# Kernel optimization log

Measured on AMD Instinct MI355X. Metric: run time of the kernel, lower is better.

The kernel has to match this reference:

```python
import jax, jax.numpy as jnp
from jax import lax

D_MODEL = 1024
BATCH = 8
SEQ = 4096
DEPTH = 4

GRID_W = 64
CTX_LEN = 256
HEAD_DIM = 64
MIX_WIDTH = D_MODEL
CONV_WIDTH_A = D_MODEL // 4
RWKV_WIDTH = 3 * D_MODEL // 8
LRU_WIDTH = MIX_WIDTH - CONV_WIDTH_A - RWKV_WIDTH
RWKV_HEADS = RWKV_WIDTH // HEAD_DIM
LRU_BLOCKS = LRU_WIDTH // HEAD_DIM
W_LORA = 64
A_LORA = 64
G_LORA = 128
RWKV_COLS = 3 * RWKV_WIDTH + W_LORA + A_LORA + G_LORA
IN_COLS = 3 * CONV_WIDTH_A + RWKV_COLS + 2 * LRU_WIDTH
D_FF = 2816
LRU_C = 8.0
LRU_CONV = 4
NORM_EPS = 1e-6
GN_EPS = 64e-5


def rmsnorm(x, g):
    xf = x.astype(jnp.float32)
    y = xf * lax.rsqrt(jnp.mean(xf * xf, axis=-1, keepdims=True) + NORM_EPS)
    return (y * g.astype(jnp.float32)).astype(x.dtype)


def adaln(cvec, w, b):
    return jnp.split(jax.nn.silu(cvec) @ w + b, 9, axis=-1)


def modulate(h, shift, scale):
    return h * (1.0 + scale) + shift


def macaron_ffn(s, m, g, w_gu, w_down):
    h = modulate(rmsnorm(s, g), m[0], m[1])
    gate, up = jnp.split(h @ w_gu, 2, axis=-1)
    return s + 0.5 * m[2] * ((jax.nn.silu(gate) * up) @ w_down)


def shift_seq(u, o):
    if o == 0:
        return u
    t_len = u.shape[-2]
    pad = [(0, 0)] * u.ndim
    if o > 0:
        pad[-2] = (0, o)
        return jnp.pad(u, pad)[..., o:o + t_len, :]
    pad[-2] = (-o, 0)
    return jnp.pad(u, pad)[..., :t_len, :]


def dwconv(u, w, offsets):
    out = w[0] * shift_seq(u, offsets[0])
    for j in range(1, len(offsets)):
        out = out + w[j] * shift_seq(u, offsets[j])
    return out


def to_col_major(t, rows):
    b, s, ch = t.shape
    return t.reshape(b, rows, GRID_W, ch).transpose(0, 2, 1, 3).reshape(b, s, ch)


def from_col_major(t, rows):
    b, s, ch = t.shape
    return t.reshape(b, GRID_W, rows, ch).transpose(0, 2, 1, 3).reshape(b, s, ch)


def short_conv_mixer(p, conv_w, line_len):
    bg, cg, xin = jnp.split(p, 3, axis=-1)
    u = cg * xin
    b, t_len, ch = u.shape
    u = u.reshape(b, t_len // line_len, line_len, ch)
    y = dwconv(u, conv_w, (-1, 0, 1)).reshape(b, t_len, ch)
    return bg * y


def rwkv_scan(s0, r, w, k, v, kk, a, reverse):
    def step(s, inp):
        r_t, w_t, k_t, v_t, kk_t, a_t = inp
        sa = jnp.einsum('bhvk,bhk->bhv', s, -kk_t)
        s = (s * w_t[:, :, None, :] + sa[..., None] * (kk_t * a_t)[:, :, None, :]
             + v_t[..., None] * k_t[:, :, None, :])
        return s, jnp.einsum('bhvk,bhk->bhv', s, r_t)
    xs = tuple(jnp.moveaxis(t, 1, 0) for t in (r, w, k, v, kk, a))
    s_fin, y = lax.scan(step, s0, xs, reverse=reverse)
    return s_fin, jnp.moveaxis(y, 0, 1)


def rwkv_mixer(p, mu, w0, w2, a0, a2, g2, k_k, k_a, r_k, lnx_g, lnx_b, init):
    dt = p.dtype
    bsz, t_len, _ = p.shape
    R = RWKV_WIDTH
    p = p + mu[0] * (shift_seq(p, -1) - p) + mu[1] * (shift_seq(p, 1) - p)
    r, k, v, dw, da, dg = jnp.split(p, [R, 2 * R, 3 * R, 3 * R + W_LORA, 3 * R + W_LORA + A_LORA], axis=-1)

    def heads(t):
        return t.astype(jnp.float32).reshape(bsz, t_len, RWKV_HEADS, HEAD_DIM)

    g = jax.nn.sigmoid(dg) @ g2
    kk = heads(k * k_k)
    kk = kk * lax.rsqrt(jnp.sum(kk * kk, axis=-1, keepdims=True) + 1e-12)
    rh, vh = heads(r), heads(v)
    rk = r_k.astype(jnp.float32).reshape(RWKV_HEADS, HEAD_DIM)
    tw = jnp.tanh(dw)
    ys, bonuses, finals = [], [], []
    for d in range(2):
        w_log = -jax.nn.softplus(-(w0[d] + tw @ w2[d]).astype(jnp.float32)) - 0.5
        decay = jnp.exp(-jnp.exp(w_log))
        a = jax.nn.sigmoid(a0[d] + da @ a2[d])
        kd = heads(k * (1.0 + (a - 1.0) * k_a))
        s_fin, y = rwkv_scan(init[d], rh, heads(decay), kd, vh, kk, heads(a), reverse=(d == 1))
        ys.append(y)
        bonuses.append(jnp.sum(rh * kd * rk, axis=-1, keepdims=True) * vh)
        finals.append(s_fin)
    y_sum = ys[0] + ys[1]
    mean = jnp.mean(y_sum, axis=-1, keepdims=True)
    var = jnp.mean(jnp.square(y_sum - mean), axis=-1, keepdims=True)
    gn = ((y_sum - mean) * lax.rsqrt(var + GN_EPS)).reshape(bsz, t_len, R) * lnx_g + lnx_b
    out = (gn + (bonuses[0] + bonuses[1]).reshape(bsz, t_len, R)) * g
    return out.astype(dt), (finals[0], finals[1])


def block_diag(u, w):
    b, t_len, _ = u.shape
    ub = u.reshape(b, t_len, LRU_BLOCKS, HEAD_DIM)
    return jnp.einsum('btni,nij->btnj', ub, w).reshape(b, t_len, LRU_WIDTH)


def _lru_combine(e1, e2):
    a1, b1 = e1
    a2, b2 = e2
    return a1 * a2, a2 * b1 + b2


def rglru_mixer(p, conv_w, conv_b, w_r, b_r, w_i, b_i, lam, init):
    dt = p.dtype
    xr, gr = jnp.split(p, 2, axis=-1)
    hs, finals = [], []
    for d, offs in enumerate(((-3, -2, -1, 0), (0, 1, 2, 3))):
        u = dwconv(xr, conv_w[d], offs) + conv_b[d]
        rg = jax.nn.sigmoid(block_diag(u, w_r[d]) + b_r[d])
        ig = jax.nn.sigmoid(block_diag(u, w_i[d]) + b_i[d])
        log_a = -LRU_C * (jax.nn.softplus(-lam[d]) * rg).astype(jnp.float32)
        a = jnp.exp(log_a)
        bterm = jnp.sqrt(-jnp.expm1(2.0 * log_a)) * (ig * u).astype(jnp.float32)
        a_cum, h = lax.associative_scan(_lru_combine, (a, bterm), reverse=(d == 1), axis=1)
        h = h + a_cum * init[d][:, None, :]
        hs.append(h)
        finals.append(h[:, -1] if d == 0 else h[:, 0])
    out = jax.nn.gelu(gr) * (hs[0] + hs[1]).astype(dt)
    return out, (finals[0], finals[1])


def token_mixers(p, line_len, conv_a, rwkv_params, lru_params, rwkv_init, lru_init):
    pa, pb, pc = jnp.split(p, [3 * CONV_WIDTH_A, 3 * CONV_WIDTH_A + RWKV_COLS], axis=-1)
    ya = short_conv_mixer(pa, conv_a, line_len)
    yb, rwkv_fin = rwkv_mixer(pb, *rwkv_params, rwkv_init)
    yc, lru_fin = rglru_mixer(pc, *lru_params, lru_init)
    return jnp.concatenate([ya, yb, yc], axis=-1), rwkv_fin, lru_fin


def setup_inputs(seed: int = 0) -> dict:
    key = jax.random.key(seed)
    ks = iter(jax.random.split(key, 48))
    L, D, R, LW = DEPTH, D_MODEL, RWKV_WIDTH, LRU_WIDTH

    def nrm(shape, scale):
        return jax.random.normal(next(ks), shape, jnp.float32) * scale

    def uni(shape, lo, hi):
        return jax.random.uniform(next(ks), shape, jnp.float32, lo, hi)

    lam_a = uni((L, 2, LW), 0.9, 0.999)
    return {
        'x': nrm((BATCH, SEQ, D), 1.0),
        'c': nrm((BATCH, D), 1.0),
        'ctx': nrm((BATCH, CTX_LEN, D), 1.0),
        'c_ctx': nrm((D,), 1.0),
        'w_mod': nrm((L, D, 9 * D), 0.5 * D ** -0.5),
        'b_mod': nrm((L, 9 * D), 0.01),
        'g_ffn1': 1.0 + nrm((L, D), 0.05),
        'w_gu1': nrm((L, D, 2 * D_FF), D ** -0.5),
        'w_down1': nrm((L, D_FF, D), D_FF ** -0.5),
        'g_mix': 1.0 + nrm((L, D), 0.05),
        'w_in': nrm((L, D, IN_COLS), D ** -0.5),
        'conv_a': nrm((L, 3, CONV_WIDTH_A), 3 ** -0.5),
        'rwkv_mu': uni((L, 2, RWKV_COLS), 0.0, 0.5),
        'rwkv_w0': uni((L, 2, R), -4.0, 1.0),
        'rwkv_w2': nrm((L, 2, W_LORA, R), 0.5 * W_LORA ** -0.5),
        'rwkv_a0': nrm((L, 2, R), 0.5),
        'rwkv_a2': nrm((L, 2, A_LORA, R), 0.5 * A_LORA ** -0.5),
        'rwkv_g2': nrm((L, G_LORA, R), G_LORA ** -0.5),
        'rwkv_kk': 0.85 + nrm((L, R), 0.05),
        'rwkv_ka': 1.0 + nrm((L, R), 0.05),
        'rwkv_rk': nrm((L, R), 0.1),
        'rwkv_lnx_g': 1.0 + nrm((L, R), 0.05),
        'rwkv_lnx_b': nrm((L, R), 0.01),
        'lru_conv_w': nrm((L, 2, LRU_CONV, LW), LRU_CONV ** -0.5),
        'lru_conv_b': nrm((L, 2, LW), 0.01),
        'lru_w_r': nrm((L, 2, LRU_BLOCKS, HEAD_DIM, HEAD_DIM), HEAD_DIM ** -0.5),
        'lru_b_r': nrm((L, 2, LW), 0.01),
        'lru_w_i': nrm((L, 2, LRU_BLOCKS, HEAD_DIM, HEAD_DIM), HEAD_DIM ** -0.5),
        'lru_b_i': nrm((L, 2, LW), 0.01),
        'lru_lam': jnp.log(lam_a) - jnp.log1p(-lam_a),
        'w_out': nrm((L, MIX_WIDTH, D), MIX_WIDTH ** -0.5),
        'g_ffn2': 1.0 + nrm((L, D), 0.05),
        'w_gu2': nrm((L, D, 2 * D_FF), D ** -0.5),
        'w_down2': nrm((L, D_FF, D), D_FF ** -0.5),
        'g_final': 1.0 + nrm((D,), 0.05),
    }


def reference(x, c, ctx, c_ctx, w_mod, b_mod, g_ffn1, w_gu1, w_down1, g_mix, w_in, conv_a,
              rwkv_mu, rwkv_w0, rwkv_w2, rwkv_a0, rwkv_a2, rwkv_g2, rwkv_kk, rwkv_ka, rwkv_rk,
              rwkv_lnx_g, rwkv_lnx_b, lru_conv_w, lru_conv_b, lru_w_r, lru_b_r, lru_w_i, lru_b_i,
              lru_lam, w_out, g_ffn2, w_gu2, w_down2, g_final):
    bsz = x.shape[0]
    rows = x.shape[1] // GRID_W
    s_ctx = ctx
    for l in range(DEPTH):
        last = l == DEPTH - 1
        m_lat = [t[:, None, :] for t in adaln(c, w_mod[l], b_mod[l])]
        m_ctx = adaln(c_ctx, w_mod[l], b_mod[l])
        x = macaron_ffn(x, m_lat[0:3], g_ffn1[l], w_gu1[l], w_down1[l])
        s_ctx = macaron_ffn(s_ctx, m_ctx[0:3], g_ffn1[l], w_gu1[l], w_down1[l])
        p_ctx = modulate(rmsnorm(s_ctx, g_mix[l]), m_ctx[3], m_ctx[4]) @ w_in[l]
        p_lat = modulate(rmsnorm(x, g_mix[l]), m_lat[3], m_lat[4]) @ w_in[l]
        col_major = l % 2 == 1
        if col_major:
            p_lat = to_col_major(p_lat, rows)
        line_len = rows if col_major else GRID_W
        rwkv_p = (rwkv_mu[l], rwkv_w0[l], rwkv_w2[l], rwkv_a0[l], rwkv_a2[l], rwkv_g2[l],
                  rwkv_kk[l], rwkv_ka[l], rwkv_rk[l], rwkv_lnx_g[l], rwkv_lnx_b[l])
        lru_p = (lru_conv_w[l], lru_conv_b[l], lru_w_r[l], lru_b_r[l], lru_w_i[l], lru_b_i[l], lru_lam[l])
        rwkv_zero = jnp.zeros((bsz, RWKV_HEADS, HEAD_DIM, HEAD_DIM), jnp.float32)
        lru_zero = jnp.zeros((bsz, LRU_WIDTH), jnp.float32)
        y_ctx, rwkv_fin, lru_fin = token_mixers(p_ctx, s_ctx.shape[1], conv_a[l], rwkv_p, lru_p,
                                                (rwkv_zero, rwkv_zero), (lru_zero, lru_zero))
        y_lat, _, _ = token_mixers(p_lat, line_len, conv_a[l], rwkv_p, lru_p, rwkv_fin, lru_fin)
        if col_major:
            y_lat = from_col_major(y_lat, rows)
        x = x + m_lat[5] * (y_lat @ w_out[l])
        x = macaron_ffn(x, m_lat[6:9], g_ffn2[l], w_gu2[l], w_down2[l])
        if not last:
            s_ctx = s_ctx + m_ctx[5] * (y_ctx @ w_out[l])
            s_ctx = macaron_ffn(s_ctx, m_ctx[6:9], g_ffn2[l], w_gu2[l], w_down2[l])
    return rmsnorm(x, g_final)
```

## Files before the change

kernel.hip:

```cpp
#include <hip/hip_runtime.h>
#include <hip/hip_cooperative_groups.h>
#include <cstdio>
#include <cstdint>
namespace cg = cooperative_groups;
namespace pg8 {
#define PG8_LAS __attribute__((address_space(3)))
typedef unsigned short bf16_t;
typedef short bf16x8 __attribute__((ext_vector_type(8)));
typedef float f32x4 __attribute__((ext_vector_type(4)));
typedef unsigned u32x4 __attribute__((ext_vector_type(4)));
constexpr int BM = 256, BK = 64, HALF = 128, HTB = HALF * BK * 2  , STAGE_BYTES = 8 * HTB, NXCD = 8, WGM = 8;

__host__ __device__ __forceinline__ int lds_byte(int r, int c) { const int st = (r >> 4) * 2 + (c >> 5), rr = r & 15, cc = c & 31, ob = rr * 64 + cc * 2; return st * 1024 + (ob ^ (((ob >> 9) & 1) << 5)); }
__host__ __device__ __forceinline__ void stage_rc(int b, int& R, int& C) { const int st = b / 1024, sb = b % 1024, swz = sb ^ (((sb >> 9) & 1) << 5); R = (st >> 1) * 16 + swz / 64; C = (st & 1) * 32 + (swz % 64) / 2; }
__host__ __device__ __forceinline__ int perm32(int rho) { const int n = rho >> 4, i = rho & 15; return 8 * (i >> 2) + 4 * n + (i & 3); }

struct Unit { int pm, pn; };
struct Gemm { const bf16_t* A; const bf16_t* Bt; int M, N, K; };

struct StaticOrder {
    int nM, nN, nwg, G, c;
    __host__ __device__ void init(int M, int N, int G_, int c_) { nM = M / BM; nN = N / BM; nwg = nM * nN; G = G_; c = c_; }
    __host__ __device__ bool next(int i, Unit& u) const {
        const long L = (long)i * G + c; if (L >= nwg) return false;
// ... 371 lines not shown
    asm volatile("s_waitcnt lgkmcnt(0)" ::: "memory");
    const int c = lane & 7;
#pragma unroll
    for (int j = 0; j < 4; ++j) { const int n = (lane >> 3) + 8 * j; const LAS float* s = scr + (8 * c) * 33 + n;
        v4u o; o.x = pk2(s[0 * 33], s[1 * 33]); o.y = pk2(s[2 * 33], s[3 * 33]); o.z = pk2(s[4 * 33], s[5 * 33]); o.w = pk2(s[6 * 33], s[7 * 33]);
        *(v4u*)(WT + (size_t)(drow0 + n) * K + k0 + 8 * c) = o; }
    asm volatile("s_waitcnt lgkmcnt(0)" ::: "memory");
}
__device__ __forceinline__ int gu_drow(int n0) { return n0 < DFF ? 256 * (n0 >> 7) + (n0 & 127) : 256 * ((n0 - DFF) >> 7) + 128 + ((n0 - DFF) & 127); }
__device__ __forceinline__ void convert_phase(const int bx, const int G, CArgsP A, bf16* wtd, int l, LAS unsigned char* lds, int lane, int wave) {
    LAS float* scr = (LAS float*)(lds + wave * 16384);
    const int gw = bx * NWAVES + wave, NGW = G * NWAVES;
    constexpr int I_GU = (D / 64) * (2 * DFF / 32), I_DN = (DFF / 64) * (D / 32), I_IN = (D / 64) * (INC / 32), I_OUT = (D / 64) * (D / 32);
    constexpr int NITEMS = 2 * I_GU + 2 * I_DN + I_IN + I_OUT;
    for (int it = gw; it < NITEMS; it += NGW) {
        int r = it;
        if (r < I_GU) { const int nblk = 2 * DFF / 32, kb = r / nblk, n0 = (r % nblk) * 32; transpose_item(A->in[I_WGU1] + (size_t)l * D * 2 * DFF, D, 2 * DFF, wtd + WT_GU1, kb, n0, gu_drow(n0), scr, lane); continue; } r -= I_GU;
        if (r < I_GU) { const int nblk = 2 * DFF / 32, kb = r / nblk, n0 = (r % nblk) * 32; transpose_item(A->in[I_WGU2] + (size_t)l * D * 2 * DFF, D, 2 * DFF, wtd + WT_GU2, kb, n0, gu_drow(n0), scr, lane); continue; } r -= I_GU;
        if (r < I_DN) { const int nblk = D / 32, kb = r / nblk, n0 = (r % nblk) * 32; transpose_item(A->in[I_WDOWN1] + (size_t)l * DFF * D, DFF, D, wtd + WT_DOWN1, kb, n0, n0, scr, lane); continue; } r -= I_DN;
        if (r < I_DN) { const int nblk = D / 32, kb = r / nblk, n0 = (r % nblk) * 32; transpose_item(A->in[I_WDOWN2] + (size_t)l * DFF * D, DFF, D, wtd + WT_DOWN2, kb, n0, n0, scr, lane); continue; } r -= I_DN;
        if (r < I_IN) { const int nblk = INC / 32, kb = r / nblk, n0 = (r % nblk) * 32; transpose_item(A->in[I_WIN] + (size_t)l * D * INC, D, INC, wtd + WT_IN, kb, n0, n0, scr, lane); continue; } r -= I_IN;
        { const int nblk = D / 32, kb = r / nblk, n0 = (r % nblk) * 32; transpose_item(A->in[I_WOUT] + (size_t)l * D * D, D, D, wtd + WT_OUT, kb, n0, n0, scr, lane); }
    }
    for (int idx = (bx * NWAVES + wave) * 64 + lane; idx < LORA_N * LORA_K; idx += G * NTHR) {
        const int n = idx % LORA_N, k = idx / LORA_N, kind = n / 384, c = n - kind * 384;
        float v = 0.f;
        if (kind < 2) { if (k < 64) v = A->in[I_W2][((size_t)(l * 2 + kind) * 64 + k) * RW + c]; }
        else if (kind < 4) { if (k >= 64 && k < 128) v = A->in[I_A2][((size_t)(l * 2 + kind - 2) * 64 + (k - 64)) * RW + c]; }
        else if (kind == 4) { if (k >= 128) v = A->in[I_G2][((size_t)l * 128 + (k - 128)) * RW + c]; }
        wtd[WT_LORA + (size_t)n * LORA_K + k] = (bf16)f2bf(v);
    }
}

__device__ __forceinline__ void norm_phase(const int bx, const int G, const float* lat, const float* ctxp, const float* g, const float* mods_l, int ishift, int iscale, bf16* H, int nrows, int lane, int wave) {
    const int gw = bx * NWAVES + wave, NGW = G * NWAVES;
    for (int r0 = gw; r0 < nrows; r0 += 2 * NGW) {
        const int r1 = r0 + NGW < nrows ? r0 + NGW : r0;
        const float* xa = r0 < MLAT ? lat + (size_t)r0 * D : ctxp + (size_t)(r0 - MLAT) * D;
        const float* xb = r1 < MLAT ? lat + (size_t)r1 * D : ctxp + (size_t)(r1 - MLAT) * D;
        f32x4 va[4], vb[4]; float sa = 0.f, sb = 0.f;
#pragma unroll
        for (int j = 0; j < 4; ++j) { va[j] = *(const f32x4*)(xa + (lane + 64 * j) * 4); vb[j] = *(const f32x4*)(xb + (lane + 64 * j) * 4); }
#pragma unroll
        for (int j = 0; j < 4; ++j) { sa += (va[j].x * va[j].x + va[j].y * va[j].y) + (va[j].z * va[j].z + va[j].w * va[j].w); sb += (vb[j].x * vb[j].x + vb[j].y * vb[j].y) + (vb[j].z * vb[j].z + vb[j].w * vb[j].w); }
        sa = wave_sum(sa); sb = wave_sum(sb);
        const float rsa = rsqrtf(sa * (1.0f / D) + 1e-6f), rsb = rsqrtf(sb * (1.0f / D) + 1e-6f);
        const int ba = r0 < MLAT ? (r0 >> 12) : 8, bb = r1 < MLAT ? (r1 >> 12) : 8;
        const float* sha = mods_l + (size_t)ba * 9216 + ishift * 1024; const float* sca = mods_l + (size_t)ba * 9216 + iscale * 1024;
        const float* shb = mods_l + (size_t)bb * 9216 + ishift * 1024; const float* scb2 = mods_l + (size_t)bb * 9216 + iscale * 1024;
#pragma unroll
        for (int j = 0; j < 4; ++j) {
            const int col = (lane + 64 * j) * 4;
            const f32x4 gg = *(const f32x4*)(g + col);
            { const f32x4 s4 = *(const f32x4*)(sha + col), c4 = *(const f32x4*)(sca + col); const f32x4 h = (va[j] * rsa) * gg * (c4 + 1.0f) + s4;
              v2u o; o.x = pk2(h.x, h.y); o.y = pk2(h.z, h.w); *(v2u*)(H + (size_t)r0 * D + col) = o; }
            if (r1 != r0) { const f32x4 s4 = *(const f32x4*)(shb + col), c4 = *(const f32x4*)(scb2 + col); const f32x4 h = (vb[j] * rsb) * gg * (c4 + 1.0f) + s4;
              v2u o; o.x = pk2(h.x, h.y); o.y = pk2(h.z, h.w); *(v2u*)(H + (size_t)r1 * D + col) = o; }
        }
    }
}
__device__ __forceinline__ void final_norm_phase(const int bx, const int G, float* xo, const float* g, int lane, int wave) {
    const int gw = bx * NWAVES + wave, NGW = G * NWAVES;
    for (int r0 = gw; r0 < MLAT; r0 += 2 * NGW) {
        const int r1 = r0 + NGW < MLAT ? r0 + NGW : r0;
        float* xa = xo + (size_t)r0 * D; float* xb = xo + (size_t)r1 * D;
        f32x4 va[4], vb[4]; float sa = 0.f, sb = 0.f;
#pragma unroll
        for (int j = 0; j < 4; ++j) { va[j] = *(const f32x4*)(xa + (lane + 64 * j) * 4); vb[j] = *(const f32x4*)(xb + (lane + 64 * j) * 4); }
#pragma unroll
        for (int j = 0; j < 4; ++j) { sa += (va[j].x * va[j].x + va[j].y * va[j].y) + (va[j].z * va[j].z + va[j].w * va[j].w); sb += (vb[j].x * vb[j].x + vb[j].y * vb[j].y) + (vb[j].z * vb[j].z + vb[j].w * vb[j].w); }
        sa = wave_sum(sa); sb = wave_sum(sb);
        const float rsa = rsqrtf(sa * (1.0f / D) + 1e-6f), rsb = rsqrtf(sb * (1.0f / D) + 1e-6f);
#pragma unroll
        for (int j = 0; j < 4; ++j) { const int col = (lane + 64 * j) * 4; const f32x4 gg = *(const f32x4*)(g + col);
            *(f32x4*)(xa + col) = (va[j] * rsa) * gg; if (r1 != r0) *(f32x4*)(xb + col) = (vb[j] * rsb) * gg; }
    }
}

__device__ __forceinline__ void pre_item(int it, int& i, int& col) {
    if (it < 2304) { const int seg = it / 768, r = it - seg * 768; i = r / 48; col = seg * 384 + (r % 48) * 8; }
    else if (it < 2560) { const int r = it - 2304; i = (r & 127) >> 3; col = 1152 + (r >> 7) * 64 + (r & 7) * 8; }
    else { const int r = it - 2560; i = r >> 4; col = 1280 + (r & 15) * 8; }
}
__device__ __forceinline__ void pre_phase(const int bx, const int G, CArgsP A, const WS& W, int l, LAS unsigned char* lds, int tid, int lane, int wave) {
    LAS float* k_s = (LAS float*)lds;
    const int odd = l & 1;
    const float* mu0 = A->in[I_MU] + (size_t)l * 2 * RC; const float* mu1 = mu0 + RC;
    const float* kkp = A->in[I_KK] + l * RW;
    bf16* AP = (bf16*)((unsigned char*)W.H + HB_AP); bf16* KT = (bf16*)((unsigned char*)W.H + HB_KT);
    for (int tile = bx; tile < NB * (QLEN / 16); tile += G) {
        const int b = tile / (QLEN / 16), q0 = (tile % (QLEN / 16)) * 16;
        const int seq_lo = q0 < CTX ? 0 : CTX, seq_hi = q0 < CTX ? CTX : QLEN;
        for (int pass = 0; pass < 2; ++pass) {
            v4u rc[3], rp[3], rn[3];
#pragma unroll
            for (int u = 0; u < 3; ++u) { const int it0 = tid + NTHR * (pass * 3 + u), it = it0 < 16 * 176 ? it0 : 16 * 176 - 1;
                int i, col; pre_item(it, i, col); const int q = q0 + i;
                const int qp = q - 1 >= seq_lo ? q - 1 : q, qn = q + 1 < seq_hi ? q + 1 : q;
                rc[u] = *(const v4u*)(W.P + (size_t)row_of(b, q, odd) * INCP + PC_RW + col);
                rp[u] = *(const v4u*)(W.P + (size_t)row_of(b, qp, odd) * INCP + PC_RW + col);
                rn[u] = *(const v4u*)(W.P + (size_t)row_of(b, qn, odd) * INCP + PC_RW + col); }
#pragma unroll
            for (int u = 0; u < 3; ++u) { const int it0 = tid + NTHR * (pass * 3 + u);
                if (it0 < 16 * 176) {
                    int i, col; pre_item(it0, i, col); const int q = q0 + i;
                    const size_t pos = (size_t)b * QLEN + q;
                    float cur[8], prv[8], nxt[8], ps[8];
                    unpack8(rc[u], cur); unpack8(rp[u], prv); unpack8(rn[u], nxt);
                    const float mp = q - 1 >= seq_lo ? 1.f : 0.f, mn = q + 1 < seq_hi ? 1.f : 0.f;
#pragma unroll
                    for (int e = 0; e < 8; ++e) ps[e] = cur[e] + mu0[col + e] * (prv[e] * mp - cur[e]) + mu1[col + e] * (nxt[e] * mn - cur[e]);
                    if (col < 384) *(v4u*)(W.sc_r + pos * RW + col) = pack8(ps);
                    else if (col < 768) {
#pragma unroll
                        for (int e = 0; e < 8; ++e) k_s[i * 384 + col - 384 + e] = ps[e];
                        *(v4u*)(KT + pos * RW + (col - 384)) = pack8(ps); }
                    else if (col < 1152) *(v4u*)(W.sc_v + pos * RW + (col - 768)) = pack8(ps);
                    else if (col < 1216) {
#pragma unroll
                        for (int e = 0; e < 8; ++e) ps[e] = tanh_fast(ps[e]);
                        *(v4u*)(AP + pos * LORA_K + (col - 1152)) = pack8(ps); }
                    else if (col < 1280) *(v4u*)(AP + pos * LORA_K + 64 + (col - 1216)) = pack8(ps);
                    else {
#pragma unroll
                        for (int e = 0; e < 8; ++e) ps[e] = sigmoidf_(ps[e]);
                        *(v4u*)(AP + pos * LORA_K + 128 + (col - 1280)) = pack8(ps); }
                }
            }
        }
        __syncthreads();
        for (int it = wave * 8 + (lane >> 3); it < 96; it += 64) {
            const int i = it / 6, h = it % 6, c = h * 64 + (lane & 7) * 8;
            float kv[8]; float ss = 0.f;
#pragma unroll
            for (int e = 0; e < 8; ++e) { kv[e] = k_s[i * 384 + c + e] * kkp[c + e]; ss += kv[e] * kv[e]; }
            const float rn = rsqrtf(reduce8(ss) + 1e-12f);
#pragma unroll
            for (int e = 0; e < 8; ++e) kv[e] *= rn;
            *(v4u*)(W.sc_kk + ((size_t)b * QLEN + q0 + i) * RW + c) = pack8(kv);
        }
        __syncthreads();
    }
}

__device__ __forceinline__ int q_of_step(int n, int d) { return d == 0 ? n : (n < CTX ? CTX - 1 - n : QLEN + CTX - 1 - n); }
constexpr int RCH = 32, RNCH = QLEN / RCH;
__device__ __forceinline__ void rwkv_scan_phase(const WS& W, int l, int blk, LAS unsigned char* lds, int tid, int lane, int wave) {
    const int item = blk >> 1, half = blk & 1;
    const int b = item / 12, rem = item % 12, h = rem >> 1, d = rem & 1, odd = l & 1;
    LAS float* buf = (LAS float*)lds;
    LAS float* ybuf = buf + 2 * RCH * 384;
    const bf16* s_omw = W.scb + (size_t)(7 + d) * SC_ELEMS; const bf16* s_b = W.scb + (size_t)(5 + d) * SC_ELEMS; const bf16* s_kd = W.scb + (size_t)(3 + d) * SC_ELEMS;
    const int rg = lane >> 4, j = lane & 15, rlA = (wave & 3) * 8 + rg, rlB = rlA + 4, rowA = half * 32 + rlA, rowB = half * 32 + rlB;
    v4u pre[3];
#define RW_LOAD(c) do { _Pragma("unroll") for (int jj = 0; jj < 3; ++jj) { const int p = tid + NTHR * jj, i = p / 48, r48 = p % 48, vec = r48 >> 3, part = r48 & 7; \
        const int q = q_of_step((c) * RCH + i, d); const size_t pos = (size_t)b * QLEN + q; \
        const bf16* base = vec == 0 ? s_omw : vec == 1 ? s_b : vec == 2 ? s_kd : vec == 3 ? W.sc_kk : vec == 4 ? W.sc_r : W.sc_v; \
        pre[jj] = *(const v4u*)(base + pos * RW + h * 64 + part * 8); } } while (0)
#define RW_STORE(c) do { _Pragma("unroll") for (int jj = 0; jj < 3; ++jj) { const int p = tid + NTHR * jj, i = p / 48, r48 = p % 48, vec = r48 >> 3, part = r48 & 7; \
        float f[8]; unpack8(pre[jj], f); if (vec == 0) { _Pragma("unroll") for (int e = 0; e < 8; ++e) f[e] = 1.0f - f[e]; } \
        LAS float* dst = buf + (((c) & 1) * RCH + i) * 384 + vec * 64 + part * 8; \
        *(LAS f32x4*)dst = (f32x4){f[0], f[1], f[2], f[3]}; *(LAS f32x4*)(dst + 4) = (f32x4){f[4], f[5], f[6], f[7]}; } } while (0)
    f32x2 SA0 = (f32x2){0.f, 0.f}, SA1 = SA0, SB0 = SA0, SB1 = SA0;
    RW_LOAD(0); RW_STORE(0);
    __syncthreads();
    for (int c = 0; c < RNCH; ++c) {
        if (c + 1 < RNCH) RW_LOAD(c + 1);
        const LAS float* cur = buf + (c & 1) * RCH * 384;
        if (wave < 4) {
        float ykA, ykB, ypA[16], ypB[16];
#define RW_LD(X, i_) do { const int ii_ = (i_) < RCH ? (i_) : RCH - 1; const LAS f32x4* bp_ = (const LAS f32x4*)(cur + ii_ * 384 + j * 4); \
        X##w = bp_[0]; X##b = bp_[16]; X##d = bp_[32]; X##k = bp_[48]; X##r = bp_[64]; X##va = cur[ii_ * 384 + 320 + rowA]; X##vb = cur[ii_ * 384 + 320 + rowB]; } while (0)
#define RW_CP(X, s_) do { \
        const f32x2 k0_ = (f32x2){X##k.x, X##k.y}, k1_ = (f32x2){X##k.z, X##k.w}; \
        const f32x2 ta_ = SA0 * k0_ + SA1 * k1_, tb_ = SB0 * k0_ + SB1 * k1_; \
        const float saA_ = -reduce16(ta_.x + ta_.y), saB_ = -reduce16(tb_.x + tb_.y); \
        const f32x2 w0_ = (f32x2){X##w.x, X##w.y}, w1_ = (f32x2){X##w.z, X##w.w}, b0_ = (f32x2){X##b.x, X##b.y}, b1_ = (f32x2){X##b.z, X##b.w}, d0_ = (f32x2){X##d.x, X##d.y}, d1_ = (f32x2){X##d.z, X##d.w}; \
        const f32x2 va2_ = (f32x2){X##va, X##va}, vb2_ = (f32x2){X##vb, X##vb}, sa2_ = (f32x2){saA_, saA_}, sb2_ = (f32x2){saB_, saB_}; \
        SA0 = SA0 * w0_ + va2_ * d0_ + sa2_ * b0_; SA1 = SA1 * w1_ + va2_ * d1_ + sa2_ * b1_; \
        SB0 = SB0 * w0_ + vb2_ * d0_ + sb2_ * b0_; SB1 = SB1 * w1_ + vb2_ * d1_ + sb2_ * b1_; \
        const f32x2 r0_ = (f32x2){X##r.x, X##r.y}, r1_ = (f32x2){X##r.z, X##r.w}; \
        const f32x2 ya_ = SA0 * r0_ + SA1 * r1_, yb_ = SB0 * r0_ + SB1 * r1_; \
        ypA[s_] = ya_.x + ya_.y; ypB[s_] = yb_.x + yb_.y; } while (0)
        f32x4 Aw, Ab, Ad, Ak, Ar, Bw, Bb, Bd, Bk, Br; float Ava, Avb, Bva, Bvb;
        RW_LD(A, 0);
#pragma unroll 1
        for (int g = 0; g < 2; ++g) {
            ykA = 0.f; ykB = 0.f;
#pragma unroll
            for (int s2 = 0; s2 < 16; s2 += 2) {
                const int i = g * 16 + s2;
                RW_LD(B, i + 1);
                __builtin_amdgcn_sched_barrier(0);
                RW_CP(A, s2);
                __builtin_amdgcn_sched_barrier(0);
                RW_LD(A, i + 2);
                __builtin_amdgcn_sched_barrier(0);
                RW_CP(B, s2 + 1);
                __builtin_amdgcn_sched_barrier(0);
            }
            ykA = rscatter16(ypA, j); ykB = rscatter16(ypB, j);
            ybuf[(g * 16 + j) * 32 + rlA] = ykA; ybuf[(g * 16 + j) * 32 + rlB] = ykB;
        }
#undef RW_LD
#undef RW_CP
        }
        __syncthreads();
        if (tid < 256) {
            const int i = tid >> 3, r4 = (tid & 7) * 4;
            const int q = q_of_step(c * RCH + i, d);
            const f32x4 yv = *(const LAS f32x4*)(ybuf + i * 32 + r4);
            v2u o; o.x = pk2(yv.x, yv.y); o.y = pk2(yv.z, yv.w);
            *(v2u*)(W.P + (size_t)row_of(b, q, odd) * INCP + PC_Y + d * RW + h * 64 + half * 32 + r4) = o;
        }
        if (c + 1 < RNCH) RW_STORE(c + 1);
        __syncthreads();
    }
#undef RW_LOAD
#undef RW_STORE
}

__device__ __forceinline__ void lru_scan_phase(CArgsP A, const WS& W, int l, int idx, LAS unsigned char* lds, int tid, int lane, int wave) {
    const int b = idx / 6, n = idx % 6, odd = l & 1;
    LAS float* gs = (LAS float*)lds;
    LAS float* xs = gs;
    LAS float* us = gs + 4 * 4096;
    LAS bf16* ub = (LAS bf16*)(us + 2 * 4096);
    const int c = tid & 63;
    float cw[2][4], cb[2], sp[2];
#pragma unroll
    for (int dd = 0; dd < 2; ++dd) {
#pragma unroll
        for (int jj = 0; jj < 4; ++jj) cw[dd][jj] = A->in[I_LCW][((size_t)(l * 2 + dd) * 4 + jj) * LW + n * 64 + c];
        cb[dd] = A->in[I_LCB][(l * 2 + dd) * LW + n * 64 + c];
        sp[dd] = softplusf_(-A->in[I_LAM][(l * 2 + dd) * LW + n * 64 + c]);
    }
    const int g = wave >> 2, jcol = (wave & 3) * 16 + (lane & 15), quad = lane >> 4;
    pg8::bf16x8 bfrag[2][2]; float gbias[2];
#pragma unroll
    for (int dd = 0; dd < 2; ++dd) {
        const float* Wsrc = (g ? A->in[I_LWI] : A->in[I_LWR]) + ((size_t)((l * 2 + dd) * 6 + n) * 64) * 64 + jcol;
#pragma unroll
        for (int ks = 0; ks < 2; ++ks)
#pragma unroll
            for (int jj = 0; jj < 8; ++jj) bfrag[dd][ks][jj] = (short)f2bf(Wsrc[(size_t)(ks * 32 + quad * 8 + jj) * 64]);
        gbias[dd] = (g ? A->in[I_LBI] : A->in[I_LBR])[(l * 2 + dd) * LW + n * 64 + jcol];
    }
    float hstate = 0.f;
    v4u pre[2][2];
#define LRU_LOAD(ch) do { _Pragma("unroll") for (int dd = 0; dd < 2; ++dd) { const int n0 = (ch) * 64; const int qlo_ = dd == 0 ? n0 : q_of_step(n0, 1) - 63; const int qb_ = dd == 0 ? qlo_ - 3 : qlo_; \
        const int slo_ = qlo_ < CTX ? 0 : CTX, shi_ = qlo_ < CTX ? CTX : QLEN; \
        _Pragma("unroll") for (int jj = 0; jj < 2; ++jj) { const int p = tid + NTHR * jj; const int t = p >> 3, part = p & 7, q = qb_ + t; \
            pre[dd][jj] = (v4u){0u, 0u, 0u, 0u}; \
            if (t < 67 && q >= slo_ && q < shi_) pre[dd][jj] = *(const v4u*)(W.P + (size_t)row_of(b, q, odd) * INCP + PC_XR + n * 64 + part * 8); } } } while (0)
    LRU_LOAD(0);
    const int tid_o = tid, lane_o = lane;
    for (int ch = 0; ch < QLEN / 64; ++ch) {
        const int n0 = ch * 64;
        int tid = tid_o, lane = lane_o; asm volatile("" : "+v"(tid), "+v"(lane));
        const int c = tid & 63, jcol = (wave & 3) * 16 + (lane & 15), quad = lane >> 4;
#pragma unroll
        for (int dd = 0; dd < 2; ++dd)
#pragma unroll
            for (int jj = 0; jj < 2; ++jj) { const int p = tid + NTHR * jj; const int t = p >> 3, part = p & 7;
                if (t < 67) { float f[8]; unpack8(pre[dd][jj], f); LAS float* dst = xs + dd * 68 * 64 + t * 64 + part * 8;
                    *(LAS f32x4*)dst = (f32x4){f[0], f[1], f[2], f[3]}; *(LAS f32x4*)(dst + 4) = (f32x4){f[4], f[5], f[6], f[7]}; } }
        __syncthreads();
        if (ch + 1 < QLEN / 64) LRU_LOAD(ch + 1);
#pragma unroll
        for (int k = 0; k < 16; ++k) { const int dd = k >> 3, t = (tid >> 6) + 8 * (k & 7); const LAS float* x = xs + dd * 68 * 64;
            const float uv = cb[dd] + cw[dd][0] * x[t * 64 + c] + cw[dd][1] * x[(t + 1) * 64 + c] + cw[dd][2] * x[(t + 2) * 64 + c] + cw[dd][3] * x[(t + 3) * 64 + c];
            us[dd * 4096 + t * 64 + c] = uv; ub[dd * 64 * 72 + t * 72 + c] = (bf16)f2bf(uv); }
        __syncthreads();
#pragma unroll
        for (int dd = 0; dd < 2; ++dd)
#pragma unroll
            for (int rt = 0; rt < 4; ++rt) {
                pg8::f32x4 acc = {0.f, 0.f, 0.f, 0.f};
#pragma unroll
                for (int ks = 0; ks < 2; ++ks) {
                    const pg8::bf16x8 afrag = *(const LAS pg8::bf16x8*)(ub + dd * 64 * 72 + (rt * 16 + (lane & 15)) * 72 + ks * 32 + quad * 8);
                    acc = __builtin_amdgcn_mfma_f32_16x16x32_bf16(afrag, bfrag[dd][ks], acc, 0, 0, 0);
                }
#pragma unroll
                for (int jj = 0; jj < 4; ++jj) gs[((dd * 2 + g) * 64 + rt * 16 + quad * 4 + jj) * 64 + jcol] = sigmoidf_(acc[jj] + gbias[dd]);
            }
        __syncthreads();
#pragma unroll
        for (int k = 0; k < 16; ++k) { const int dd = k >> 3, t = (tid >> 6) + 8 * (k & 7);
            LAS float* ga = gs + (dd * 2) * 4096 + t * 64 + c; LAS float* gb = ga + 4096;
            const float rgv = *ga, igv = *gb, u = us[dd * 4096 + t * 64 + c];
            const float log_a = -8.0f * sp[dd] * rgv;
            const float a = __expf(log_a);
            const float bt = __builtin_amdgcn_sqrtf(fmaxf(1.0f - a * a, 0.f)) * (igv * u);
            *ga = a; *gb = bt; }
        __syncthreads();
        if (wave < 2) {
            const int dd = wave; const int qlo = dd == 0 ? n0 : q_of_step(n0, 1) - 63;
            const LAS float* ga = gs + (dd * 2) * 4096 + lane;
#pragma unroll 8
            for (int s = 0; s < 64; ++s) { const int t = dd == 0 ? s : 63 - s;
                hstate = ga[t * 64] * hstate + ga[4096 + t * 64];
                W.H[(size_t)row_of(b, qlo + t, odd) * D + dd * LW + n * 64 + lane] = (bf16)f2bf(hstate); }
        }
        __syncthreads();
    }
#undef LRU_LOAD
}

__device__ __forceinline__ void post_phase(const int bx, const int G, CArgsP A, const WS& W, int l, LAS unsigned char* lds, int tid, int lane, int wave) {
    LAS float* hs = (LAS float*)lds;
    const int odd = l & 1;
    const float* cwa = A->in[I_CONVA] + (size_t)l * 3 * 256;
    const float* rk = A->in[I_RK] + l * RW; const float* lng = A->in[I_LNG] + l * RW; const float* lnb = A->in[I_LNB] + l * RW;
    bf16* Y = W.H;
    for (int tile = bx; tile < NB * (QLEN / 16); tile += G) {
        const int b = tile / (QLEN / 16), q0 = (tile % (QLEN / 16)) * 16;
        for (int it = tid; it < 16 * 48; it += NTHR) { const int i = it / 48, col = (it % 48) * 8; const size_t row = row_of(b, q0 + i, odd);
            float h0[8], h1[8]; unpack8(*(const v4u*)(W.H + row * D + col), h0); unpack8(*(const v4u*)(W.H + row * D + LW + col), h1);
#pragma unroll
            for (int e = 0; e < 8; ++e) hs[i * 384 + col + e] = h0[e] + h1[e]; }
        __syncthreads();
        v4u grv[2];
#pragma unroll
        for (int u = 0; u < 2; ++u) { const int it0 = tid + NTHR * u, it = it0 < 16 * 48 ? it0 : 16 * 48 - 1; const int i = it / 48, col = (it % 48) * 8;
            grv[u] = *(const v4u*)(W.P + (size_t)row_of(b, q0 + i, odd) * INCP + PC_GR + col); }
        {   const int it = tid, i = it >> 5, col = (it & 31) * 8, q = q0 + i;
            int lo, hi; if (q < CTX) { lo = 0; hi = CTX; } else { lo = CTX + ((q - CTX) & ~63); hi = lo + 64; }
            const size_t row = row_of(b, q, odd), rp = row_of(b, q - 1 >= lo ? q - 1 : q, odd), rn = row_of(b, q + 1 < hi ? q + 1 : q, odd);
            const float mp = q - 1 >= lo ? 1.f : 0.f, mn = q + 1 < hi ? 1.f : 0.f;
            const v4u l0 = *(const v4u*)(W.P + row * INCP + PC_BG + col), l1 = *(const v4u*)(W.P + row * INCP + PC_CG + col), l2 = *(const v4u*)(W.P + row * INCP + PC_XIN + col);
            const v4u l3 = *(const v4u*)(W.P + rp * INCP + PC_CG + col), l4 = *(const v4u*)(W.P + rp * INCP + PC_XIN + col);
            const v4u l5 = *(const v4u*)(W.P + rn * INCP + PC_CG + col), l6 = *(const v4u*)(W.P + rn * INCP + PC_XIN + col);
            float bg[8], c0[8], x0[8], c1[8], x1[8], c2[8], x2[8], y[8];
            unpack8(l0, bg); unpack8(l1, c0); unpack8(l2, x0); unpack8(l3, c1); unpack8(l4, x1); unpack8(l5, c2); unpack8(l6, x2);
#pragma unroll
            for (int e = 0; e < 8; ++e) y[e] = bg[e] * (cwa[256 + col + e] * (c0[e] * x0[e]) + mp * cwa[col + e] * (c1[e] * x1[e]) + mn * cwa[512 + col + e] * (c2[e] * x2[e]));
            *(v4u*)(Y + row * D + col) = pack8(y); }
        for (int it = wave * 8 + (lane >> 3); it < 96; it += 64) {
            const int i = it / 6, h = it % 6, c = h * 64 + (lane & 7) * 8, q = q0 + i;
            const size_t row = row_of(b, q, odd), pos = (size_t)b * QLEN + q;
            float y0[8], y1[8], rr[8], vv[8], k0[8], k1[8], gg[8];
            unpack8(*(const v4u*)(W.P + row * INCP + PC_Y + c), y0); unpack8(*(const v4u*)(W.P + row * INCP + PC_Y + RW + c), y1);
            unpack8(*(const v4u*)(W.sc_r + pos * RW + c), rr); unpack8(*(const v4u*)(W.sc_v + pos * RW + c), vv);
            unpack8(*(const v4u*)(W.scb + (size_t)3 * SC_ELEMS + pos * RW + c), k0); unpack8(*(const v4u*)(W.scb + (size_t)4 * SC_ELEMS + pos * RW + c), k1);
            unpack8(*(const v4u*)(W.P + row * INCP + PC_G + c), gg);
            float sum = 0.f, bon = 0.f;
#pragma unroll
            for (int e = 0; e < 8; ++e) { y0[e] += y1[e]; sum += y0[e]; bon += rr[e] * (k0[e] + k1[e]) * rk[c + e]; }
            const float mean = reduce8(sum) * (1.0f / 64.0f); bon = reduce8(bon);
            float sq = 0.f;
#pragma unroll
            for (int e = 0; e < 8; ++e) { y0[e] -= mean; sq += y0[e] * y0[e]; }
            const float rstd = rsqrtf(reduce8(sq) * (1.0f / 64.0f) + 64e-5f);
#pragma unroll
            for (int e = 0; e < 8; ++e) y0[e] = (y0[e] * rstd * lng[c + e] + lnb[c + e] + bon * vv[e]) * gg[e];
            *(v4u*)(Y + row * D + 256 + c) = pack8(y0);
        }
#pragma unroll
        for (int u = 0; u < 2; ++u) { const int it = tid + NTHR * u;
            if (it < 16 * 48) { const int i = it / 48, col = (it % 48) * 8; const size_t row = row_of(b, q0 + i, odd);
                float gr[8], o[8]; unpack8(grv[u], gr);
#pragma unroll
                for (int e = 0; e < 8; ++e) o[e] = gelu_tanh(gr[e]) * hs[i * 384 + col + e];
                *(v4u*)(Y + row * D + 640 + col) = pack8(o); } }
        __syncthreads();
    }
}

#define XB_TMO      128
#define XB_XCNT(j)  (256  + 64 * (j))
#define XB_XSUB(j)  (1280 + 64 * (j))
#define XB_XGEN(j)  (2304 + 64 * (j))
#define XB_TOP      3328
#define XB_TOPGEN   3392
#define XCD_BAR_WORDS 3456
#define XB_SPIN_CAP (1u << 18)

__device__ __forceinline__ unsigned xb_ld(unsigned* p)              { return __hip_atomic_load(p, __ATOMIC_RELAXED, __HIP_MEMORY_SCOPE_AGENT); }
__device__ __forceinline__ unsigned xb_add(unsigned* p, unsigned v) { return __hip_atomic_fetch_add(p, v, __ATOMIC_RELAXED, __HIP_MEMORY_SCOPE_AGENT); }
__device__ __forceinline__ unsigned xb_xcc_id() { return (unsigned)__builtin_amdgcn_s_getreg((3 << 11) | 20) & 0xFu; }
#define XB_SPIN(cond, bar) do { unsigned _sp = 0; while (cond) { __builtin_amdgcn_s_sleep(1); \
    if ((++_sp & 255u) == 0u) { if (xb_ld(&(bar)[XB_TMO])) break; if (_sp > XB_SPIN_CAP) { atomicAdd(&(bar)[XB_TMO], 1u); break; } } } } while (0)

struct XcdBarrier {
    unsigned* bar; unsigned x;
    volatile LAS unsigned* st;
};

__device__ __forceinline__ XcdBarrier xcd_barrier_post(unsigned* bar, volatile LAS unsigned* st) {
    XcdBarrier b; b.bar = bar; b.x = xb_xcc_id(); b.st = st;
    if (threadIdx.x == 0) (void)xb_add(&bar[XB_XCNT(b.x)], 1u);
    return b;
}
__device__ __forceinline__ void xcd_barrier_complete(unsigned* bar, unsigned x, unsigned& nloc, unsigned& nx) {
    const unsigned G = gridDim.x * gridDim.y * gridDim.z;
    unsigned sum, cnt, mine, sp = 0u;
    for (;;) {
        sum = 0u; cnt = 0u; mine = 0u;
#pragma unroll
        for (unsigned j = 0; j < 16; ++j) { const unsigned c = xb_ld(&bar[XB_XCNT(j)]); sum += c; cnt += (c > 0u) ? 1u : 0u; mine = (j == x) ? c : mine; }
        if (sum == G) break;
        __builtin_amdgcn_s_sleep(1);
        if ((++sp & 255u) == 0u) { if (xb_ld(&bar[XB_TMO])) break; if (sp > XB_SPIN_CAP) { atomicAdd(&bar[XB_TMO], 1u); break; } }
    }
    nloc = mine > 0u ? mine : 1u; nx = cnt > 0u ? cnt : 1u;
}

__device__ __forceinline__ void xcd_barrier(const XcdBarrier& b) {
    asm volatile("s_waitcnt vmcnt(0)" ::: "memory");
    __syncthreads();
    if (threadIdx.x == 0) {
        unsigned* bar = b.bar;
        __builtin_amdgcn_s_waitcnt(0);
        unsigned nloc = b.st[0], nx = b.st[1];
        if (nloc == 0u) { xcd_barrier_complete(bar, b.x, nloc, nx); b.st[0] = nloc; b.st[1] = nx; }
        const unsigned old = xb_add(&bar[XB_XSUB(b.x)], 1u);
        const unsigned gen = old / nloc;
        if (old + 1u == (gen + 1u) * nloc) {
            __builtin_amdgcn_fence(__ATOMIC_RELEASE, "agent");
            asm volatile("s_waitcnt vmcnt(0)" ::: "memory");
            const unsigned og = xb_add(&bar[XB_TOP], 1u);
            const unsigned tg = og / nx;
            if (og + 1u == (tg + 1u) * nx) xb_add(&bar[XB_TOPGEN], 1u);
            else XB_SPIN(xb_ld(&bar[XB_TOPGEN]) == tg, bar);
            __builtin_amdgcn_fence(__ATOMIC_ACQUIRE, "agent");
            xb_add(&bar[XB_XGEN(b.x)], 1u);
            asm volatile("s_waitcnt vmcnt(0)" ::: "memory");
        } else {
            XB_SPIN(xb_ld(&bar[XB_XGEN(b.x)]) == gen, bar);
            __builtin_amdgcn_fence(__ATOMIC_ACQUIRE, "agent");
            asm volatile("s_waitcnt vmcnt(0)" ::: "memory");
        }
    }
    __syncthreads();
}

constexpr int PH_PER_LAYER = 13, N_PHASES = 1 + DEPTH * PH_PER_LAYER + 1;
__global__ void __launch_bounds__(NTHR, 2) fwd_megakernel(Args A0) {
    extern __shared__ __attribute__((aligned(16))) unsigned char lds_raw[];
    LAS unsigned char* lds = (LAS unsigned char*)lds_raw;
    cg::grid_group grid = cg::this_grid();
    const int ph_lo = A0.ph_lo, ph_hi = A0.ph_hi;
    volatile LAS unsigned* bst = (volatile LAS unsigned*)(lds + 131072);
    if (threadIdx.x < 2) bst[threadIdx.x] = 0u;
    __syncthreads();
    const XcdBarrier xbar = xcd_barrier_post((unsigned*)(A0.ws + WS_BAR), bst);
    const int wave0 = __builtin_amdgcn_readfirstlane((int)threadIdx.x >> 6);
    bool rep_done = false; (void)rep_done;
    for (int ph = ph_lo; ph < ph_hi; ++ph) {
        CArgsP A = (CArgsP)__builtin_amdgcn_kernarg_segment_ptr();
        asm volatile("" : "+s"(A) :: "memory");
        int G = gridDim.x, bx = blockIdx.x, wave = wave0;
        asm volatile("" : "+s"(G), "+s"(bx), "+s"(wave));
#define IDS() int lane; asm volatile("v_mbcnt_lo_u32_b32 %0, -1, 0\n\tv_mbcnt_hi_u32_b32 %0, -1, %0" : "=v"(lane)); const int tid = wave * 64 + lane; (void)tid
        const WS W = make_ws(A->ws);
        if (ph == 0) { IDS(); mods_phase(bx, G, A, W, lds, tid, lane, wave); convert_phase(bx, G, A, W.wt, 0, lds, lane, wave); }
        else if (ph == N_PHASES - 1) { IDS(); final_norm_phase(bx, G, A->out, A->in[I_GFINAL], lane, wave); }
// ... 83 lines not shown
```

Measured before the change: 10.68 ms.

## Warp-specialize RWKV scan loads and vectorize LRU state stores via LDS

In the RWKV scan, waves 0-3 now only run the recurrence while waves 4-7 prefetch the next chunk, stage it into LDS and flush the previous chunk's outputs. The output buffer is double-buffered so each chunk iteration needs one barrier instead of two. In the LRU scan, the two scanning waves write hidden states to LDS, and all threads then store them to global memory as packed 8-wide bf16 vectors instead of scalar 2-byte stores. The cost is more registers for the loader waves and extra LDS traffic, and the loop relies on tid-256 indexing assuming 512 threads.

New measurement: 10.24 ms. 4.2% less time.

```diff
diff --git a/kernel.hip b/kernel.hip
--- a/kernel.hip
+++ b/kernel.hip
@@ -547,22 +547,31 @@
     LAS float* ybuf = buf + 2 * RCH * 384;
     const bf16* s_omw = W.scb + (size_t)(7 + d) * SC_ELEMS; const bf16* s_b = W.scb + (size_t)(5 + d) * SC_ELEMS; const bf16* s_kd = W.scb + (size_t)(3 + d) * SC_ELEMS;
     const int rg = lane >> 4, j = lane & 15, rlA = (wave & 3) * 8 + rg, rlB = rlA + 4, rowA = half * 32 + rlA, rowB = half * 32 + rlB;
-    v4u pre[3];
-#define RW_LOAD(c) do { _Pragma("unroll") for (int jj = 0; jj < 3; ++jj) { const int p = tid + NTHR * jj, i = p / 48, r48 = p % 48, vec = r48 >> 3, part = r48 & 7; \
+    v4u pre[6];
+    const int t4 = tid - 256;
+#define RW_LOAD(c) do { _Pragma("unroll") for (int jj = 0; jj < 6; ++jj) { const int p = t4 + 256 * jj, i = p / 48, r48 = p % 48, vec = r48 >> 3, part = r48 & 7; \
         const int q = q_of_step((c) * RCH + i, d); const size_t pos = (size_t)b * QLEN + q; \
         const bf16* base = vec == 0 ? s_omw : vec == 1 ? s_b : vec == 2 ? s_kd : vec == 3 ? W.sc_kk : vec == 4 ? W.sc_r : W.sc_v; \
         pre[jj] = *(const v4u*)(base + pos * RW + h * 64 + part * 8); } } while (0)
-#define RW_STORE(c) do { _Pragma("unroll") for (int jj = 0; jj < 3; ++jj) { const int p = tid + NTHR * jj, i = p / 48, r48 = p % 48, vec = r48 >> 3, part = r48 & 7; \
+#define RW_STORE(c) do { _Pragma("unroll") for (int jj = 0; jj < 6; ++jj) { const int p = t4 + 256 * jj, i = p / 48, r48 = p % 48, vec = r48 >> 3, part = r48 & 7; \
         float f[8]; unpack8(pre[jj], f); if (vec == 0) { _Pragma("unroll") for (int e = 0; e < 8; ++e) f[e] = 1.0f - f[e]; } \
         LAS float* dst = buf + (((c) & 1) * RCH + i) * 384 + vec * 64 + part * 8; \
         *(LAS f32x4*)dst = (f32x4){f[0], f[1], f[2], f[3]}; *(LAS f32x4*)(dst + 4) = (f32x4){f[4], f[5], f[6], f[7]}; } } while (0)
     f32x2 SA0 = (f32x2){0.f, 0.f}, SA1 = SA0, SB0 = SA0, SB1 = SA0;
-    RW_LOAD(0); RW_STORE(0);
+#define RW_FLUSH(c) do { const int i = t4 >> 3, r4 = (t4 & 7) * 4; const int q = q_of_step((c) * RCH + i, d); \
+        const f32x4 yv = *(const LAS f32x4*)(ybuf + ((c) & 1) * RCH * 32 + i * 32 + r4); \
+        v2u o; o.x = pk2(yv.x, yv.y); o.y = pk2(yv.z, yv.w); \
+        *(v2u*)(W.P + (size_t)row_of(b, q, odd) * INCP + PC_Y + d * RW + h * 64 + half * 32 + r4) = o; } while (0)
+    if (wave >= 4) { RW_LOAD(0); RW_STORE(0); }
     __syncthreads();
     for (int c = 0; c < RNCH; ++c) {
-        if (c + 1 < RNCH) RW_LOAD(c + 1);
         const LAS float* cur = buf + (c & 1) * RCH * 384;
-        if (wave < 4) {
+        LAS float* yb = ybuf + (c & 1) * RCH * 32;
+        if (wave >= 4) {
+            if (c + 1 < RNCH) RW_LOAD(c + 1);
+            if (c > 0) RW_FLUSH(c - 1);
+            if (c + 1 < RNCH) RW_STORE(c + 1);
+        } else {
         float ykA, ykB, ypA[16], ypB[16];
 #define RW_LD(X, i_) do { const int ii_ = (i_) < RCH ? (i_) : RCH - 1; const LAS f32x4* bp_ = (const LAS f32x4*)(cur + ii_ * 384 + j * 4); \
         X##w = bp_[0]; X##b = bp_[16]; X##d = bp_[32]; X##k = bp_[48]; X##r = bp_[64]; X##va = cur[ii_ * 384 + 320 + rowA]; X##vb = cur[ii_ * 384 + 320 + rowB]; } while (0)
@@ -595,22 +604,15 @@
                 __builtin_amdgcn_sched_barrier(0);
             }
             ykA = rscatter16(ypA, j); ykB = rscatter16(ypB, j);
-            ybuf[(g * 16 + j) * 32 + rlA] = ykA; ybuf[(g * 16 + j) * 32 + rlB] = ykB;
+            yb[(g * 16 + j) * 32 + rlA] = ykA; yb[(g * 16 + j) * 32 + rlB] = ykB;
         }
 #undef RW_LD
 #undef RW_CP
         }
         __syncthreads();
-        if (tid < 256) {
-            const int i = tid >> 3, r4 = (tid & 7) * 4;
-            const int q = q_of_step(c * RCH + i, d);
-            const f32x4 yv = *(const LAS f32x4*)(ybuf + i * 32 + r4);
-            v2u o; o.x = pk2(yv.x, yv.y); o.y = pk2(yv.z, yv.w);
-            *(v2u*)(W.P + (size_t)row_of(b, q, odd) * INCP + PC_Y + d * RW + h * 64 + half * 32 + r4) = o;
-        }
-        if (c + 1 < RNCH) RW_STORE(c + 1);
-        __syncthreads();
-    }
+    }
+    if (wave >= 4) RW_FLUSH(RNCH - 1);
+#undef RW_FLUSH
 #undef RW_LOAD
 #undef RW_STORE
 }
@@ -692,13 +694,20 @@
         __syncthreads();
         if (wave < 2) {
             const int dd = wave; const int qlo = dd == 0 ? n0 : q_of_step(n0, 1) - 63;
-            const LAS float* ga = gs + (dd * 2) * 4096 + lane;
+            const LAS float* ga = gs + (dd * 2) * 4096 + lane; LAS float* hb = us + dd * 4096 + lane;
+            (void)qlo;
 #pragma unroll 8
             for (int s = 0; s < 64; ++s) { const int t = dd == 0 ? s : 63 - s;
                 hstate = ga[t * 64] * hstate + ga[4096 + t * 64];
-                W.H[(size_t)row_of(b, qlo + t, odd) * D + dd * LW + n * 64 + lane] = (bf16)f2bf(hstate); }
-        }
-        __syncthreads();
+                hb[t * 64] = hstate; }
+        }
+        __syncthreads();
+#pragma unroll
+        for (int k = 0; k < 2; ++k) { const int p = tid + NTHR * k, dd = p >> 9, t = (p >> 3) & 63, part = p & 7;
+            const int qlo = dd == 0 ? n0 : q_of_step(n0, 1) - 63;
+            const LAS f32x4* hp = (const LAS f32x4*)(us + dd * 4096 + t * 64 + part * 8);
+            const f32x4 h0 = hp[0], h1 = hp[1]; const float hv[8] = {h0.x, h0.y, h0.z, h0.w, h1.x, h1.y, h1.z, h1.w};
+            *(v4u*)(W.H + (size_t)row_of(b, qlo + t, odd) * D + dd * LW + n * 64 + part * 8) = pack8(hv); }
     }
 #undef LRU_LOAD
 }
```
